# Kernel optimization log

Measured on AMD Instinct MI355X. Metric: run time of the kernel, lower is better.

Reference implementation:

```python
"""Hybrid conditioned decoder trunk: 4 interleaved layers (FoX forgetting attention / DeepSeek-V3 multi-head latent attention), each followed by a squared-ReLU MLP, with adaLN shift/scale/gate conditioning from a per-sequence vector c.

Inputs:
  x          (BATCH, SEQ, D_MODEL) float32 residual stream
  c          (BATCH, D_MODEL) float32 conditioning vector
  positions  (BATCH, SEQ) int32 absolute token positions (rotary for MLA heads)
  per-layer parameters (leading axis = layer or per-mixer-type layer index)
Output:
  (BATCH, SEQ, D_MODEL) final RMS-normalised hidden states.
"""
import jax, jax.numpy as jnp
from jax import lax

D_MODEL = 1024
BATCH = 16
SEQ = 2048
DEPTH = 4

N_MIXERS = 2
N_FOX = (DEPTH + 1) // 2
N_MLA = DEPTH // 2
FOX_HEADS = 16
FOX_HEAD_DIM = D_MODEL // FOX_HEADS
MLA_HEADS = 16
MLA_NOPE_DIM = D_MODEL // MLA_HEADS
MLA_ROPE_DIM = MLA_NOPE_DIM // 2
MLA_V_DIM = D_MODEL // MLA_HEADS
MLA_Q_RANK = D_MODEL // 4
MLA_KV_RANK = D_MODEL // 8
D_FF = 4 * D_MODEL
Q_BLOCK = 128
ROPE_THETA = 10000.0
NORM_EPS = 1e-6
N_MOD = 6


def rms_norm(x, g):
    x32 = x.astype(jnp.float32)
    y = x32 * lax.rsqrt(jnp.mean(x32 * x32, axis=-1, keepdims=True) + NORM_EPS)
    return y.astype(x.dtype) * g


def causal_block_attention(logits_fn, v):
    """Causal softmax attention swept over 128-query blocks.
    logits_fn(q0, q1) -> float32 logits (B, H, q1-q0, q1) for queries [q0,q1) vs keys [0,q1).
    v: (B, S, H, Dv). Returns (B, S, H, Dv)."""
    S = v.shape[1]
    outs = []
    for qb in range(S // Q_BLOCK):
        q0, q1 = qb * Q_BLOCK, (qb + 1) * Q_BLOCK
        logits = logits_fn(q0, q1)
        allowed = jnp.arange(q1)[None, :] <= jnp.arange(q0, q1)[:, None]
        logits = jnp.where(allowed, logits, -jnp.inf)
        p = jax.nn.softmax(logits, axis=-1).astype(v.dtype)
        outs.append(jnp.einsum('bhqk,bkhd->bqhd', p, v[:, :q1]))
    return jnp.concatenate(outs, axis=1)


def rope_cos_sin(positions, dim):
    inv_freq = ROPE_THETA ** (-jnp.arange(0, dim, 2, dtype=jnp.float32) / dim)
    ang = positions.astype(jnp.float32)[..., None] * inv_freq
    return jnp.cos(ang), jnp.sin(ang)


def apply_rope(x, cos, sin):
    half = x.shape[-1] // 2
    x1, x2 = x[..., :half], x[..., half:]
    cos = cos.astype(x.dtype)
    sin = sin.astype(x.dtype)
    return jnp.concatenate([x1 * cos - x2 * sin, x2 * cos + x1 * sin], axis=-1)


def fox_mixer(h, w_in, b_f, w_out):
    """Forgetting attention: logit[t,s] = q_t.k_s/sqrt(d) + sum_{s<j<=t} log f_j (per head)."""
    B, S, _ = h.shape
    proj = h @ w_in
    q = proj[..., :D_MODEL].reshape(B, S, FOX_HEADS, FOX_HEAD_DIM)
    k = proj[..., D_MODEL:2 * D_MODEL].reshape(B, S, FOX_HEADS, FOX_HEAD_DIM)
    v = proj[..., 2 * D_MODEL:3 * D_MODEL].reshape(B, S, FOX_HEADS, FOX_HEAD_DIM)
    log_f = jax.nn.log_sigmoid((proj[..., 3 * D_MODEL:] + b_f).astype(jnp.float32))
    F = jnp.cumsum(log_f, axis=1).transpose(0, 2, 1)
    scale = FOX_HEAD_DIM ** -0.5

    def logits_fn(q0, q1):
        s = jnp.einsum('bqhd,bkhd->bhqk', q[:, q0:q1], k[:, :q1],
                       preferred_element_type=jnp.float32)
        return s * scale + (F[:, :, q0:q1, None] - F[:, :, None, :q1])

    o = causal_block_attention(logits_fn, v)
    return o.reshape(B, S, D_MODEL) @ w_out


def mla_mixer(h, cos, sin, w_dq, q_norm_g, w_uq, w_dkv, kv_norm_g, w_ukv, w_out):
    """DeepSeek-V3 multi-head latent attention with low-rank q / kv and a decoupled shared rotary key."""
    B, S, _ = h.shape
    cq = rms_norm(h @ w_dq, q_norm_g)
    q = (cq @ w_uq).reshape(B, S, MLA_HEADS, MLA_NOPE_DIM + MLA_ROPE_DIM)
    q_nope = q[..., :MLA_NOPE_DIM]
    q_rope = apply_rope(q[..., MLA_NOPE_DIM:], cos[:, :, None, :], sin[:, :, None, :])
    dkv = h @ w_dkv
    ckv = rms_norm(dkv[..., :MLA_KV_RANK], kv_norm_g)
    k_rope = apply_rope(dkv[..., MLA_KV_RANK:], cos, sin)
    kv = (ckv @ w_ukv).reshape(B, S, MLA_HEADS, MLA_NOPE_DIM + MLA_V_DIM)
    k_nope = kv[..., :MLA_NOPE_DIM]
    v = kv[..., MLA_NOPE_DIM:]
    scale = (MLA_NOPE_DIM + MLA_ROPE_DIM) ** -0.5

    def logits_fn(q0, q1):
        s = jnp.einsum('bqhd,bkhd->bhqk', q_nope[:, q0:q1], k_nope[:, :q1],
                       preferred_element_type=jnp.float32)
        s = s + jnp.einsum('bqhd,bkd->bhqk', q_rope[:, q0:q1], k_rope[:, :q1],
                           preferred_element_type=jnp.float32)
        return s * scale

    o = causal_block_attention(logits_fn, v)
    return o.reshape(B, S, MLA_HEADS * MLA_V_DIM) @ w_out


def sq_relu_mlp(h, w1, w2):
    a = jax.nn.relu(h @ w1)
    return (a * a) @ w2


def setup_inputs(seed: int = 0) -> dict:
    key = jax.random.key(seed)
    ks = iter(jax.random.split(key, 32))
    D = D_MODEL

    def nrm(shape, fan_in, mult=1.0):
        return jax.random.normal(next(ks), shape, jnp.float32) * (mult * fan_in ** -0.5)

    def gain(shape):
        return 1.0 + 0.02 * jax.random.normal(next(ks), shape, jnp.float32)

    x = jax.random.normal(next(ks), (BATCH, SEQ, D), jnp.float32)
    c = jax.random.normal(next(ks), (BATCH, D), jnp.float32)
    offs = jax.random.randint(next(ks), (BATCH, 1), 0, 4096, dtype=jnp.int32)
    positions = (jnp.arange(SEQ, dtype=jnp.int32)[None, :] + offs).astype(jnp.int32)
    return {
        "x": x,
        "c": c,
        "positions": positions,
        "ada_w": nrm((DEPTH, D, N_MOD * D), D),
        "ada_b": 0.02 * jax.random.normal(next(ks), (DEPTH, N_MOD * D), jnp.float32),
        "norm_mix_g": gain((DEPTH, D)),
        "norm_mlp_g": gain((DEPTH, D)),
        "fox_w_in": nrm((N_FOX, D, 3 * D + FOX_HEADS), D),
        "fox_b_f": jax.random.uniform(next(ks), (N_FOX, FOX_HEADS), jnp.float32, 2.0, 6.0),
        "fox_w_out": nrm((N_FOX, D, D), D),
        "mla_w_dq": nrm((N_MLA, D, MLA_Q_RANK), D),
        "mla_q_norm_g": gain((N_MLA, MLA_Q_RANK)),
        "mla_w_uq": nrm((N_MLA, MLA_Q_RANK, MLA_HEADS * (MLA_NOPE_DIM + MLA_ROPE_DIM)), MLA_Q_RANK),
        "mla_w_dkv": nrm((N_MLA, D, MLA_KV_RANK + MLA_ROPE_DIM), D),
        "mla_kv_norm_g": gain((N_MLA, MLA_KV_RANK)),
        "mla_w_ukv": nrm((N_MLA, MLA_KV_RANK, MLA_HEADS * (MLA_NOPE_DIM + MLA_V_DIM)), MLA_KV_RANK),
        "mla_w_out": nrm((N_MLA, MLA_HEADS * MLA_V_DIM, D), MLA_HEADS * MLA_V_DIM),
        "mlp_w1": nrm((DEPTH, D, D_FF), D),
        "mlp_w2": nrm((DEPTH, D_FF, D), D_FF),
        "final_norm_g": gain((D,)),
    }


def reference(x, c, positions, ada_w, ada_b, norm_mix_g, norm_mlp_g,
              fox_w_in, fox_b_f, fox_w_out,
              mla_w_dq, mla_q_norm_g, mla_w_uq, mla_w_dkv, mla_kv_norm_g, mla_w_ukv, mla_w_out,
              mlp_w1, mlp_w2, final_norm_g):
    cos, sin = rope_cos_sin(positions, MLA_ROPE_DIM)
    c_act = jax.nn.silu(c)
    for i in range(DEPTH):
        mod = (c_act @ ada_w[i] + ada_b[i])[:, None, :]
        sh_m, sc_m, g_m, sh_f, sc_f, g_f = jnp.split(mod, N_MOD, axis=-1)
        h = rms_norm(x, norm_mix_g[i]) * (1 + sc_m) + sh_m
        j = i // N_MIXERS
        if i % N_MIXERS == 0:
            y = fox_mixer(h, fox_w_in[j], fox_b_f[j], fox_w_out[j])
        else:
            y = mla_mixer(h, cos, sin, mla_w_dq[j], mla_q_norm_g[j], mla_w_uq[j],
                          mla_w_dkv[j], mla_kv_norm_g[j], mla_w_ukv[j], mla_w_out[j])
        x = x + g_m * y
        h = rms_norm(x, norm_mlp_g[i]) * (1 + sc_f) + sh_f
        x = x + g_f * sq_relu_mlp(h, mlp_w1[i], mlp_w2[i])
    return rms_norm(x, final_norm_g)
```

## Files before the change

kernel.hip:

```cpp
#include <hip/hip_runtime.h>
#include <hip/hip_cooperative_groups.h>
#include <cstdio>
#include <cstdint>
namespace cg = cooperative_groups;
#define LAS __attribute__((address_space(3)))
typedef unsigned short bf16;
typedef short bf16x8 __attribute__((ext_vector_type(8)));
typedef short s16x4 __attribute__((ext_vector_type(4)));
typedef float f32x16 __attribute__((ext_vector_type(16)));
typedef float f32x4 __attribute__((ext_vector_type(4)));
typedef float f32x2 __attribute__((ext_vector_type(2)));
typedef unsigned u32x4 __attribute__((ext_vector_type(4)));
typedef unsigned u32x2 __attribute__((ext_vector_type(2)));

constexpr int NB = 16, SEQ = 2048, DM = 1024, NH = 16, FF = 4096, DEPTH = 4;
constexpr int M = NB * SEQ;
constexpr int NTHR = 512, NWAVE = 8;
constexpr float EPS = 1e-6f, LOG2E = 1.4426950408889634f;
constexpr size_t MiB = 1u << 20;
constexpr size_t WS_BIG = 0;
constexpr size_t WS_Q = 0, WS_K = 96 * MiB, WS_V = 192 * MiB;
constexpr size_t WS_H = 256 * MiB;
constexpr size_t WS_CQ = 320 * MiB, WS_CKV = 336 * MiB;
constexpr size_t WS_W = 344 * MiB;
constexpr size_t W_FOX = 0, W_FOX_STRIDE = 8 * MiB;
constexpr size_t W_MLA = 16 * MiB, W_MLA_STRIDE = 5 * MiB;
constexpr size_t W_MLP = 26 * MiB, W_MLP_STRIDE = 16 * MiB;
constexpr size_t WS_MOD = 436 * MiB;
constexpr size_t WS_CS = 438 * MiB;
constexpr size_t WS_LF = 442 * MiB;
constexpr size_t WS_SSQQ = 444 * MiB, WS_SSQKV = 445 * MiB;
constexpr size_t WS_END = 446 * MiB;
static_assert(WS_W + W_MLP + 4 * W_MLP_STRIDE <= WS_MOD, "weights fit");
constexpr int LDS_BYTES = 135168;

namespace pg8 {
#define PG8_LAS __attribute__((address_space(3)))
typedef unsigned short bf16_t;
typedef short bf16x8 __attribute__((ext_vector_type(8)));
typedef float f32x4 __attribute__((ext_vector_type(4)));
typedef unsigned u32x4 __attribute__((ext_vector_type(4)));
constexpr int BM = 256, BK = 64, HALF = 128, HTB = HALF * BK * 2  , STAGE_BYTES = 8 * HTB, NXCD = 8, WGM = 8;

__host__ __device__ __forceinline__ int lds_byte(int r, int c) { const int st = (r >> 4) * 2 + (c >> 5), rr = r & 15, cc = c & 31, ob = rr * 64 + cc * 2; return st * 1024 + (ob ^ (((ob >> 9) & 1) << 5)); }
__host__ __device__ __forceinline__ void stage_rc(int b, int& R, int& C) { const int st = b / 1024, sb = b % 1024, swz = sb ^ (((sb >> 9) & 1) << 5); R = (st >> 1) * 16 + swz / 64; C = (st & 1) * 32 + (swz % 64) / 2; }
__host__ __device__ __forceinline__ int perm32(int rho) { const int n = rho >> 4, i = rho & 15; return 8 * (i >> 2) + 4 * n + (i & 3); }

struct Unit { int pm, pn; };
struct Gemm { const bf16_t* A; const bf16_t* Bt; int M, N, K; };

struct StaticOrder {
    int nM, nN, nwg, G, c;
    __host__ __device__ void init(int M, int N, int G_, int c_) { nM = M / BM; nN = N / BM; nwg = nM * nN; G = G_; c = c_; }
    __host__ __device__ bool next(int i, Unit& u) const {
        const long L = (long)i * G + c; if (L >= nwg) return false;
        int wgid = (int)L; { const int q = nwg / NXCD, r = nwg % NXCD, xcd = wgid % NXCD, off = wgid / NXCD; wgid = (xcd < r ? xcd * (q + 1) : r * (q + 1) + (xcd - r) * q) + off; }
        const int nig = WGM * nN, gid = wgid / nig, fm = gid * WGM, gsz = (nM - fm) < WGM ? (nM - fm) : WGM;
        u.pm = fm + ((wgid % nig) % gsz); u.pn = (wgid % nig) / gsz; return true;
    }
    __device__ __forceinline__ void a_ready(const Unit&) const {}
    __device__ __forceinline__ void done(const Unit&) const {}
};

__device__ __forceinline__ unsigned cvt_pk_bf16(float lo, float hi) { unsigned r; asm volatile("v_cvt_pk_bf16_f32 %0, %1, %2" : "=v"(r) : "v"(lo), "v"(hi)); return r; }
typedef float f32x2 __attribute__((ext_vector_type(2)));
typedef unsigned u32x2 __attribute__((ext_vector_type(2)));
#define GAS __attribute__((address_space(1)))
typedef GAS bf16_t gbf16; typedef GAS float gf32; typedef GAS unsigned char gu8;
constexpr float RMS_EPS = 1e-6f;
__device__ __forceinline__ u32x4 pack8(const f32x4& v0, const f32x4& v1) { u32x4 w; w.x = cvt_pk_bf16(v0[0], v0[1]); w.y = cvt_pk_bf16(v0[2], v0[3]); w.z = cvt_pk_bf16(v1[0], v1[1]); w.w = cvt_pk_bf16(v1[2], v1[3]); return w; }
__device__ __forceinline__ u32x2 pack4(const f32x4& v) { u32x2 w; w.x = cvt_pk_bf16(v[0], v[1]); w.y = cvt_pk_bf16(v[2], v[3]); return w; }

struct EpiQkvFox {
    static constexpr bool PERM = true, AFTER_DRAIN = false;
    unsigned char* ws; float qscale;
    __device__ __forceinline__ void operator()(const f32x4 (&acc)[2][2][4][2], const Unit& u, int wr, int wc, int fr, int fq) const {
        gbf16* Q = (gbf16*)((gu8*)ws + WS_Q); gbf16* Kp = (gbf16*)((gu8*)ws + WS_K); gbf16* V = (gbf16*)((gu8*)ws + WS_V);
        const int row0 = u.pm * BM + wr * 64 + fr;
        const int t = u.pn >> 2;
        const int cin0 = (u.pn & 3) * BM + wc * 32 + 8 * fq;
        const float sc = (t == 0) ? qscale : 1.f;
#pragma unroll
        for (int ai = 0; ai < 2; ++ai)
#pragma unroll
            for (int m = 0; m < 4; ++m) { const unsigned row = (unsigned)(row0 + ai * HALF + m * 16);
#pragma unroll
                for (int bj = 0; bj < 2; ++bj) { const int cin = cin0 + bj * HALF;
                    gbf16* dst = (t == 2) ? (V + row * 1024 + cin) : ((t == 0 ? Q : Kp) + row * 1280 + (cin >> 6) * 80 + (cin & 63));
                    *(GAS u32x4*)dst = pack8(acc[ai][bj][m][0] * sc, acc[ai][bj][m][1] * sc); } }
    }
};
struct EpiRelu2 {
    static constexpr bool PERM = true, AFTER_DRAIN = false;
    unsigned char* ws;
    __device__ __forceinline__ void operator()(const f32x4 (&acc)[2][2][4][2], const Unit& u, int wr, int wc, int fr, int fq) const {
        gbf16* H = (gbf16*)((gu8*)ws + WS_BIG);
        const int row0 = u.pm * BM + wr * 64 + fr; const int col0 = u.pn * BM + wc * 32 + 8 * fq;
#pragma unroll
        for (int ai = 0; ai < 2; ++ai)
#pragma unroll
            for (int m = 0; m < 4; ++m) { gbf16* rowp = H + (unsigned)(row0 + ai * HALF + m * 16) * 4096u + (unsigned)col0;
#pragma unroll
                for (int bj = 0; bj < 2; ++bj) { f32x4 v0 = acc[ai][bj][m][0], v1 = acc[ai][bj][m][1];
#pragma unroll
                    for (int j = 0; j < 4; ++j) { const float a = fmaxf(v0[j], 0.f), b = fmaxf(v1[j], 0.f); v0[j] = a * a; v1[j] = b * b; }
                    *(GAS u32x4*)(rowp + bj * HALF) = pack8(v0, v1); } }
    }
};
struct EpiResid {
    static constexpr bool PERM = false, AFTER_DRAIN = false;
    const float* base_; float* out_; const float* gate_;
    __device__ __forceinline__ void operator()(const f32x4 (&acc)[2][2][4][2], const Unit& u, int wr, int wc, int fr, int fq) const {
        const gf32* base = (const gf32*)base_; gf32* out = (gf32*)out_; const gf32* gate = (const gf32*)gate_;
        const int row0 = u.pm * BM + wr * 64 + fr; const int col0 = u.pn * BM + wc * 32 + 4 * fq;
        const gf32* gp = gate + (size_t)(u.pm >> 3) * 6144 + col0;
        f32x4 gv[2][2];
#pragma unroll
        for (int bj = 0; bj < 2; ++bj)
#pragma unroll
            for (int n = 0; n < 2; ++n) gv[bj][n] = *(const GAS f32x4*)(gp + bj * HALF + n * 16);
#pragma unroll
        for (int ai = 0; ai < 2; ++ai)
#pragma unroll
            for (int m = 0; m < 4; ++m) { const unsigned off = (unsigned)(row0 + ai * HALF + m * 16) * 1024u + (unsigned)col0;
#pragma unroll
                for (int bj = 0; bj < 2; ++bj)
#pragma unroll
                    for (int n = 0; n < 2; ++n) { const f32x4 bs = *(const GAS f32x4*)(base + off + bj * HALF + n * 16);
                        *(GAS f32x4*)(out + off + bj * HALF + n * 16) = bs + gv[bj][n] * acc[ai][bj][m][n]; } }
    }
};
struct EpiMlaKv {
    static constexpr bool PERM = true, AFTER_DRAIN = false;
    unsigned char* ws;
    __device__ __forceinline__ void operator()(const f32x4 (&acc)[2][2][4][2], const Unit& u, int wr, int wc, int fr, int fq) const {
        const gf32* ssq = (const gf32*)((gu8*)ws + WS_SSQKV); gbf16* Kp = (gbf16*)((gu8*)ws + WS_K); gbf16* V = (gbf16*)((gu8*)ws + WS_V);
        const int row0 = u.pm * BM + wr * 64 + fr;
        const int t = u.pn >> 2; const int cin0 = (u.pn & 3) * BM + wc * 32 + 8 * fq;
#pragma unroll
        for (int ai = 0; ai < 2; ++ai)
#pragma unroll
            for (int m = 0; m < 4; ++m) { const unsigned row = (unsigned)(row0 + ai * HALF + m * 16);
                const f32x4 s4 = *(const GAS f32x4*)(ssq + row * 4);
                const float rs = __builtin_amdgcn_rsqf(((s4[0] + s4[1]) + (s4[2] + s4[3])) * (1.0f / 128.0f) + RMS_EPS);
#pragma unroll
                for (int bj = 0; bj < 2; ++bj) { const int cin = cin0 + bj * HALF;
                    gbf16* dst = t ? (V + row * 1024 + cin) : (Kp + row * 1536 + (cin >> 6) * 96 + (cin & 63));
                    *(GAS u32x4*)dst = pack8(acc[ai][bj][m][0] * rs, acc[ai][bj][m][1] * rs); }
                asm volatile("" ::: "memory"); }
    }
};
struct EpiMlaQ {
    static constexpr bool PERM = false, AFTER_DRAIN = false;
    unsigned char* ws; float qscale;
    __device__ __forceinline__ void operator()(const f32x4 (&acc)[2][2][4][2], const Unit& u, int wr, int wc, int fr, int fq) const {
        const gf32* ssq = (const gf32*)((gu8*)ws + WS_SSQQ); const gf32* cst = (const gf32*)((gu8*)ws + WS_CS); gbf16* Q = (gbf16*)((gu8*)ws + WS_Q);
        const int row0 = u.pm * BM + wr * 64 + fr;
#pragma unroll
        for (int ai = 0; ai < 2; ++ai)
#pragma unroll
            for (int m = 0; m < 4; ++m) { const unsigned row = (unsigned)(row0 + ai * HALF + m * 16);
                const f32x4 s4 = *(const GAS f32x4*)(ssq + row * 4);
                const float rs = qscale * __builtin_amdgcn_rsqf(((s4[0] + s4[1]) + (s4[2] + s4[3])) * (1.0f / 256.0f) + RMS_EPS);
                if (u.pn < 4) {
#pragma unroll
                    for (int bj = 0; bj < 2; ++bj)
#pragma unroll
                        for (int n = 0; n < 2; ++n) { const int cin = u.pn * BM + bj * HALF + wc * 32 + n * 16 + 4 * fq;
                            *(GAS u32x2*)(Q + row * 1536 + (cin >> 6) * 96 + (cin & 63)) = pack4(acc[ai][bj][m][n] * rs); }
                } else {
                    const f32x4 cs = *(const GAS f32x4*)(cst + row * 32 + 4 * fq), sn = *(const GAS f32x4*)(cst + row * 32 + 16 + 4 * fq);
#pragma unroll
                    for (int bj = 0; bj < 2; ++bj) { const int head = ((u.pn - 4) * BM + bj * HALF + wc * 32) >> 5;
                        const f32x4 x1 = acc[ai][bj][m][0] * rs, x2 = acc[ai][bj][m][1] * rs;
                        gbf16* dst = Q + row * 1536 + head * 96 + 64 + 4 * fq;
                        *(GAS u32x2*)dst = pack4(x1 * cs - x2 * sn); *(GAS u32x2*)(dst + 16) = pack4(x2 * cs + x1 * sn); }
                }
                asm volatile("" ::: "memory");
            }
    }
};
struct EpiMlaDown {
    static constexpr bool PERM = false, AFTER_DRAIN = false;
    unsigned char* ws;
    __device__ __forceinline__ void operator()(const f32x4 (&acc)[2][2][4][2], const Unit& u, int wr, int wc, int fr, int fq) const {
// ... 307 lines not shown
        for (int j = 0; j < 4; ++j) { v[j] = xr[64 * j]; ss += (v[j][0] * v[j][0] + v[j][1] * v[j][1]) + (v[j][2] * v[j][2] + v[j][3] * v[j][3]); }
        const float rstd = __builtin_amdgcn_rsqf(wave_sum(ss) * (1.0f / DM) + EPS);
        const f32x4* gp = (const f32x4*)g + lane;
#pragma unroll
        for (int j = 0; j < 4; ++j) xr[64 * j] = (v[j] * rstd) * gp[64 * j];
    }
}

__device__ __forceinline__ void fox_cumsum(const float* lf, bf16* Qb, bf16* Kb, LAS unsigned char* lds) {
    const int BID = obid(), GSZ = ogrid(); int tid_ = threadIdx.x; asm volatile("" : "+v"(tid_));
    const int tid = tid_, lane = tid & 63, wave = __builtin_amdgcn_readfirstlane(tid >> 6);
    LAS float* wtot = (LAS float*)lds;
    for (int bh = BID; bh < NB * NH; bh += GSZ) {
        const int b = bh >> 4, h = bh & 15; const int s0 = 4 * tid;
        float a[4];
#pragma unroll
        for (int i = 0; i < 4; ++i) a[i] = lf[((size_t)(b * SEQ + s0 + i)) * 16 + h];
        a[1] += a[0]; a[2] += a[1]; a[3] += a[2];
        float xs = a[3];
#pragma unroll
        for (int off = 1; off < 64; off <<= 1) { const float t = __shfl_up(xs, off); if (lane >= off) xs += t; }
        if (lane == 63) wtot[wave] = xs;
        __syncthreads();
        float base = 0.f;
#pragma unroll
        for (int w = 0; w < NWAVE; ++w) { const float t = wtot[w]; if (w < wave) base += t; }
        const float excl = xs - a[3] + base;
#pragma unroll
        for (int i = 0; i < 4; ++i) {
            const float F = (a[i] + excl) * LOG2E;
            const unsigned fh = f2bf(F); const float r1 = F - bf2f(fh); const unsigned fm = f2bf(r1); const float r2 = r1 - bf2f(fm); const unsigned fl = f2bf(r2);
            const size_t tok = (size_t)(b * SEQ + s0 + i);
            u32x4* qd = (u32x4*)(Qb + tok * 1280 + h * 80 + 64); u32x4* kd = (u32x4*)(Kb + tok * 1280 + h * 80 + 64);
            unsigned zz = 0u; asm volatile("" : "+v"(zz));
            qd[0] = (u32x4){0x3F803F80u, 0x3F80u | (fh << 16), fm | (fl << 16), zz}; qd[1] = (u32x4){zz, zz, zz, zz};
            kd[0] = (u32x4){(fh ^ 0x8000u) | ((fm ^ 0x8000u) << 16), (fl ^ 0x8000u) | (0x3F80u << 16), 0x3F803F80u, zz}; kd[1] = (u32x4){zz, zz, zz, zz};
        }
        __syncthreads();
    }
}

__device__ __forceinline__ int crow(int r, int hi) { return (r & 3) + 8 * (r >> 2) + 4 * hi; }
__device__ __forceinline__ unsigned cvtpk(float lo, float hi) { typedef __bf16 bf16x2_t __attribute__((ext_vector_type(2))); f32x2 v = {lo, hi}; bf16x2_t b = __builtin_convertvector(v, bf16x2_t); return __builtin_bit_cast(unsigned, b); }
typedef short v4i16_t __attribute__((ext_vector_type(4)));
__device__ __forceinline__ s16x4 vtr(const LAS unsigned char* p) { return __builtin_bit_cast(s16x4, __builtin_amdgcn_ds_read_tr16_b64_v4i16((LAS v4i16_t*)p)); }
#define MFMA32(a, b, c) __builtin_amdgcn_mfma_f32_32x32x16_bf16((a), (b), (c), 0, 0, 0)

template <int NKS>
__device__ __forceinline__ void attn_phase(LAS unsigned char* lds, const bf16* Q, const bf16* K, const bf16* V, bf16* O) {
    constexpr int QKD = 16 * NKS, QP = 16 * QKD, RS = QKD * 2 + 16, KCH = QKD / 8, NKC = 64 * KCH;
    constexpr int KB_BYTES = 64 * RS, L_K = 0, L_V = 2 * KB_BYTES, L_WS = L_V + 2 * 8192, L_ST = L_WS + NWAVE * 128;
    static_assert(L_ST + NWAVE * 4096 <= LDS_BYTES, "attention LDS");
    const int BID = obid(), GSZ = ogrid(); int tid_ = threadIdx.x; asm volatile("" : "+v"(tid_));
    const int tid = tid_, lane = tid & 63, r32 = lane & 31, hi = lane >> 5; const int wid = __builtin_amdgcn_readfirstlane(tid >> 6);
    LAS float* wsf = (LAS float*)(lds + L_WS) + wid * 32;
    LAS bf16* stg = (LAS bf16*)(lds + L_ST) + wid * 2048;
    const int kr0 = tid / KCH, kc0 = tid % KCH, kr1 = (tid + 512) / KCH, kc1 = (tid + 512) % KCH; const bool has1 = (tid + 512) < NKC;
    const int vr = tid >> 3, vc = tid & 7;
    const int kl0 = kr0 * RS + kc0 * 16, kl1 = kr1 * RS + kc1 * 16;
    const int vl = vr * 128 + ((((vc >> 2) ^ ((vr >> 1) & 1))) * 64) + (vc & 3) * 16;
    const int kfb = r32 * RS + hi * 16;
    const int i16 = lane & 15, qq = i16 >> 2, pp = i16 & 3, blk = (lane >> 4) & 1, swz = (qq >> 1) & 1;
    const int vfb0 = (4 * hi + qq) * 128 + 32 * blk + 8 * pp + swz * 64, vfb1 = (4 * hi + qq) * 128 + 32 * blk + 8 * pp + (swz ^ 1) * 64;
    for (int bh = BID; bh < NB * NH; bh += GSZ) {
        const int b = bh >> 4, h = bh & 15; const size_t rowbase = (size_t)b * SEQ;
        const bf16* Kh = K + rowbase * QP + h * QKD; const bf16* Vh = V + rowbase * DM + h * 64;
        for (int qi = 0; qi < SEQ / 256; ++qi) {
            const int qb = (SEQ / 256 - 1) - qi; const int q0 = qb * 256; const int NT = 4 * qb + 4; const int NTw = 4 * qb + (wid >> 1) + 1;
            const int qabs = q0 + wid * 32 + r32;
            const bf16* Qw = Q + (rowbase + qabs) * QP + h * QKD + hi * 8;
            bf16x8 qr[NKS];
#pragma unroll
            for (int ks = 0; ks < NKS; ++ks) qr[ks] = *(const bf16x8*)(Qw + ks * 16);
            u32x4 ka, kb2, va;
            ka = *(const u32x4*)(Kh + (size_t)kr0 * QP + kc0 * 8); if (has1) kb2 = *(const u32x4*)(Kh + (size_t)kr1 * QP + kc1 * 8);
            va = *(const u32x4*)(Vh + (size_t)vr * DM + vc * 8);
            *(LAS u32x4*)(lds + L_K + kl0) = ka; if (has1) *(LAS u32x4*)(lds + L_K + kl1) = kb2; *(LAS u32x4*)(lds + L_V + vl) = va;
            __syncthreads();
            float mrow = -1e30f, lrow = 0.f; f32x16 o0, o1;
#pragma unroll
            for (int i = 0; i < 16; ++i) { o0[i] = 0.f; o1[i] = 0.f; }
            for (int t = 0; t < NT; ++t) {
                const int buf = t & 1;
                const bool more = (t + 1 < NT);
                if (more) { const size_t ro = (size_t)(t + 1) * 64;
                    ka = *(const u32x4*)(Kh + (ro + kr0) * QP + kc0 * 8); if (has1) kb2 = *(const u32x4*)(Kh + (ro + kr1) * QP + kc1 * 8);
                    va = *(const u32x4*)(Vh + (ro + vr) * DM + vc * 8); }
                if (t < NTw) {
                    const LAS unsigned char* Kl = lds + L_K + buf * KB_BYTES + kfb; const LAS unsigned char* Vl = lds + L_V + buf * 8192;
                    f32x16 p0, p1;
#pragma unroll
                    for (int i = 0; i < 16; ++i) { p0[i] = 0.f; p1[i] = 0.f; }
#pragma unroll
                    for (int ks = 0; ks < NKS; ++ks) { const bf16x8 a0 = *(const LAS bf16x8*)(Kl + ks * 32), a1 = *(const LAS bf16x8*)(Kl + 32 * RS + ks * 32);
                        p0 = MFMA32(a0, qr[ks], p0); p1 = MFMA32(a1, qr[ks], p1); }
                    if (64 * t + 63 > q0 + wid * 32) {
                        const int kb0 = 64 * t + 4 * hi;
#pragma unroll
                        for (int i = 0; i < 16; ++i) { const int kv = kb0 + (i & 3) + 8 * (i >> 2); if (kv > qabs) p0[i] = -INFINITY; if (kv + 32 > qabs) p1[i] = -INFINITY; }
                    }
                    float rm = fmaxf(p0[0], p1[0]);
#pragma unroll
                    for (int i = 1; i < 16; ++i) rm = fmaxf(rm, fmaxf(p0[i], p1[i]));
                    rm = fmaxf(rm, __shfl_xor(rm, 32));
                    const float mn = fmaxf(mrow, rm); const float alpha = __builtin_amdgcn_exp2f(mrow - mn); mrow = mn;
                    float ls = 0.f;
#pragma unroll
                    for (int i = 0; i < 16; ++i) { p0[i] = __builtin_amdgcn_exp2f(p0[i] - mn); p1[i] = __builtin_amdgcn_exp2f(p1[i] - mn); ls += p0[i] + p1[i]; }
                    lrow = lrow * alpha + ls;
                    if (!__all(alpha == 1.0f)) {
                        if (hi == 0) wsf[r32] = alpha;
                        asm volatile("" ::: "memory");
#pragma unroll
                        for (int g4 = 0; g4 < 4; ++g4) { const f32x4 a = *(const LAS f32x4*)(wsf + 8 * g4 + 4 * hi);
#pragma unroll
                            for (int j = 0; j < 4; ++j) { o0[4 * g4 + j] *= a[j]; o1[4 * g4 + j] *= a[j]; } }
                    }
                    bf16x8 PA[4];
                    { u32x4 w;
                      w = (u32x4){cvtpk(p0[0], p0[1]), cvtpk(p0[2], p0[3]), cvtpk(p0[4], p0[5]), cvtpk(p0[6], p0[7])}; PA[0] = __builtin_bit_cast(bf16x8, w);
                      w = (u32x4){cvtpk(p0[8], p0[9]), cvtpk(p0[10], p0[11]), cvtpk(p0[12], p0[13]), cvtpk(p0[14], p0[15])}; PA[1] = __builtin_bit_cast(bf16x8, w);
                      w = (u32x4){cvtpk(p1[0], p1[1]), cvtpk(p1[2], p1[3]), cvtpk(p1[4], p1[5]), cvtpk(p1[6], p1[7])}; PA[2] = __builtin_bit_cast(bf16x8, w);
                      w = (u32x4){cvtpk(p1[8], p1[9]), cvtpk(p1[10], p1[11]), cvtpk(p1[12], p1[13]), cvtpk(p1[14], p1[15])}; PA[3] = __builtin_bit_cast(bf16x8, w); }
#pragma unroll
                    for (int kk = 0; kk < 4; ++kk) {
                        const s16x4 l0 = vtr(Vl + vfb0 + kk * 2048), h0 = vtr(Vl + vfb0 + kk * 2048 + 1024);
                        const s16x4 l1 = vtr(Vl + vfb1 + kk * 2048), h1 = vtr(Vl + vfb1 + kk * 2048 + 1024);
                        const bf16x8 b0 = (bf16x8){l0[0], l0[1], l0[2], l0[3], h0[0], h0[1], h0[2], h0[3]};
                        const bf16x8 b1 = (bf16x8){l1[0], l1[1], l1[2], l1[3], h1[0], h1[1], h1[2], h1[3]};
                        o0 = MFMA32(PA[kk], b0, o0); o1 = MFMA32(PA[kk], b1, o1);
                    }
                }
                if (more) { const int nb = buf ^ 1;
                    *(LAS u32x4*)(lds + L_K + nb * KB_BYTES + kl0) = ka; if (has1) *(LAS u32x4*)(lds + L_K + nb * KB_BYTES + kl1) = kb2; *(LAS u32x4*)(lds + L_V + nb * 8192 + vl) = va; }
                __syncthreads();
            }
            lrow += __shfl_xor(lrow, 32);
            if (hi == 0) wsf[r32] = 1.0f / lrow;
            asm volatile("" ::: "memory");
#pragma unroll
            for (int g4 = 0; g4 < 4; ++g4) { const f32x4 a = *(const LAS f32x4*)(wsf + 8 * g4 + 4 * hi);
#pragma unroll
                for (int j = 0; j < 4; ++j) { const int i = 4 * g4 + j; const int orow = crow(i, hi);
                    stg[orow * 64 + r32] = (bf16)f2bf(o0[i] * a[j]); stg[orow * 64 + 32 + r32] = (bf16)f2bf(o1[i] * a[j]); } }
            asm volatile("s_waitcnt lgkmcnt(0)" ::: "memory");
            bf16* Ow = O + (rowbase + q0 + wid * 32) * DM + h * 64;
#pragma unroll
            for (int i = 0; i < 4; ++i) { const int row = i * 8 + (lane >> 3), ch = lane & 7; const u32x4 v = *(const LAS u32x4*)(stg + row * 64 + ch * 8); *(u32x4*)(Ow + (size_t)row * DM + ch * 8) = v; }
            __syncthreads();
        }
    }
}

constexpr int PTR_OFF = 131072;
__device__ __forceinline__ const float* inptr(LAS unsigned char* lds, int i) {
    unsigned off = PTR_OFF + 8 * i; asm volatile("" : "+v"(off));
    const u32x2 v = *(const LAS u32x2*)(lds + off);
    const unsigned lo = __builtin_amdgcn_readfirstlane(v.x), hi = __builtin_amdgcn_readfirstlane(v.y);
    return (const float*)(((unsigned long long)hi << 32) | lo);
}
__global__ void __launch_bounds__(NTHR, 2) trunk_fwd(Params p) {
    extern __shared__ __attribute__((aligned(16))) unsigned char lds_raw[];
    LAS unsigned char* lds = (LAS unsigned char*)lds_raw;
    cg::grid_group grid = cg::this_grid();
#ifndef NO_PRO
    prologue(p, lds);
#endif
    if (threadIdx.x < 22) { const unsigned long long v = (threadIdx.x < 20) ? (unsigned long long)p.in[threadIdx.x < 20 ? threadIdx.x : 0] : (threadIdx.x == 20 ? (unsigned long long)p.out : (unsigned long long)p.ws);
        ((LAS unsigned long long*)(lds + PTR_OFF))[threadIdx.x] = v; }
    __syncthreads();
    grid.sync();
#define WSP ((unsigned char*)inptr(lds, 21))
#define XRES ((float*)inptr(lds, 20))
#pragma nounroll
    for (int l = 0; l < DEPTH; ++l) {
        const int j = l >> 1; const bool fox = (l & 1) == 0;
#ifndef NO_NORM
        { unsigned char* ws = WSP; const float* modl = (const float*)(ws + WS_MOD) + (size_t)l * 16 * 6144;
          norm_phase((l == 0) ? inptr(lds, I_X) : XRES, inptr(lds, I_GMIX) + l * DM, modl + 0, modl + 1024, (bf16*)(ws + WS_H), fox, inptr(lds, I_FWIN) + (size_t)j * DM * 3088, inptr(lds, I_FBF) + j * 16, (float*)(ws + WS_LF), lds); }
#endif
        grid.sync();
        if (fox) {
#ifndef NO_CUM
            { unsigned char* ws = WSP; fox_cumsum((const float*)(ws + WS_LF), (bf16*)(ws + WS_Q), (bf16*)(ws + WS_K), lds); }
#endif
#ifndef NO_G1F
            { unsigned char* ws = WSP; const bf16* WinT = (const bf16*)(ws + WS_W + W_FOX + (size_t)j * W_FOX_STRIDE);
              pg8::Gemm g{(const bf16*)(ws + WS_H), WinT, M, 3072, DM}; pg8::StaticOrder S; S.init(M, 3072, ogrid(), obid());
              pg8::EpiQkvFox E{ws, 0.125f * LOG2E};
              pg8::gemm_phase<pg8::EpiQkvFox, pg8::StaticOrder, true, true>(lds, g, S, E); }
#endif
            grid.sync();
#ifndef NO_ATT5
            { unsigned char* ws = WSP; attn_phase<5>(lds, (const bf16*)(ws + WS_Q), (const bf16*)(ws + WS_K), (const bf16*)(ws + WS_V), (bf16*)(ws + WS_H)); }
#endif
            grid.sync();
        } else {
#ifndef NO_GD
            { unsigned char* ws = WSP; const bf16* WdT = (const bf16*)(ws + WS_W + W_MLA + (size_t)j * W_MLA_STRIDE);
              pg8::Gemm g{(const bf16*)(ws + WS_H), WdT, M, 512, DM}; pg8::StaticOrder S; S.init(M, 512, ogrid(), obid());
              pg8::EpiMlaDown E{ws};
              pg8::gemm_phase<pg8::EpiMlaDown, pg8::StaticOrder, true, true>(lds, g, S, E); }
#endif
            grid.sync();
#ifndef NO_GQ
            { unsigned char* ws = WSP; const bf16* WuqT = (const bf16*)(ws + WS_W + W_MLA + (size_t)j * W_MLA_STRIDE) + (size_t)512 * 1024;
              int Kq = 256; asm volatile("" : "+s"(Kq));
              pg8::Gemm g{(const bf16*)(ws + WS_CQ), WuqT, M, 1536, Kq}; pg8::StaticOrder S; S.init(M, 1536, ogrid(), obid());
              pg8::EpiMlaQ E{ws, 0.10206207261596575f * LOG2E};
              pg8::gemm_phase<pg8::EpiMlaQ, pg8::StaticOrder, true, true>(lds, g, S, E); }
#endif
#ifndef NO_GKV
            { unsigned char* ws = WSP; const bf16* WukvT = (const bf16*)(ws + WS_W + W_MLA + (size_t)j * W_MLA_STRIDE) + (size_t)512 * 1024 + (size_t)1536 * 256;
              int Kkv = 128; asm volatile("" : "+s"(Kkv));
              pg8::Gemm g{(const bf16*)(ws + WS_CKV), WukvT, M, 2048, Kkv}; pg8::StaticOrder S; S.init(M, 2048, ogrid(), obid());
              pg8::EpiMlaKv E{ws};
              pg8::gemm_phase<pg8::EpiMlaKv, pg8::StaticOrder, true, true>(lds, g, S, E); }
#endif
            grid.sync();
#ifndef NO_ATT6
            { unsigned char* ws = WSP; attn_phase<6>(lds, (const bf16*)(ws + WS_Q), (const bf16*)(ws + WS_K), (const bf16*)(ws + WS_V), (bf16*)(ws + WS_H)); }
#endif
            grid.sync();
        }
#ifndef NO_GO
        { unsigned char* ws = WSP; const float* modl = (const float*)(ws + WS_MOD) + (size_t)l * 16 * 6144;
          const bf16* WoutT = fox ? (const bf16*)(ws + WS_W + W_FOX + (size_t)j * W_FOX_STRIDE) + (size_t)3072 * DM : (const bf16*)(ws + WS_W + W_MLA + (size_t)j * W_MLA_STRIDE + 3 * MiB);
          float* xres = XRES;
          pg8::Gemm g{(const bf16*)(ws + WS_H), WoutT, M, DM, DM}; pg8::StaticOrder S; S.init(M, DM, ogrid(), obid());
          pg8::EpiResid E{(l == 0) ? inptr(lds, I_X) : xres, xres, modl + 2048};
          pg8::gemm_phase<pg8::EpiResid, pg8::StaticOrder, true, true>(lds, g, S, E); }
#endif
        grid.sync();
#ifndef NO_NORM2
        { unsigned char* ws = WSP; const float* modl = (const float*)(ws + WS_MOD) + (size_t)l * 16 * 6144;
          norm_phase(XRES, inptr(lds, I_GMLP) + l * DM, modl + 3072, modl + 4096, (bf16*)(ws + WS_H), false, nullptr, nullptr, nullptr, lds); }
#endif
        grid.sync();
#ifndef NO_GU
        { unsigned char* ws = WSP; const bf16* W1T = (const bf16*)(ws + WS_W + W_MLP + (size_t)l * W_MLP_STRIDE);
          pg8::Gemm g{(const bf16*)(ws + WS_H), W1T, M, FF, DM}; pg8::StaticOrder S; S.init(M, FF, ogrid(), obid());
          pg8::EpiRelu2 E{ws};
          pg8::gemm_phase<pg8::EpiRelu2, pg8::StaticOrder, true, true>(lds, g, S, E); }
#endif
        grid.sync();
#ifndef NO_GDN
        { unsigned char* ws = WSP; const float* modl = (const float*)(ws + WS_MOD) + (size_t)l * 16 * 6144;
          const bf16* W2T = (const bf16*)(ws + WS_W + W_MLP + (size_t)l * W_MLP_STRIDE) + (size_t)FF * DM;
          float* xres = XRES;
          pg8::Gemm g{(const bf16*)(ws + WS_BIG), W2T, M, DM, FF}; pg8::StaticOrder S; S.init(M, DM, ogrid(), obid());
          pg8::EpiResid E{xres, xres, modl + 5120};
          pg8::gemm_phase<pg8::EpiResid, pg8::StaticOrder, true, true>(lds, g, S, E); }
#endif
        grid.sync();
    }
    final_norm(XRES, inptr(lds, I_GFIN));
}

extern "C" void kernel_launch(void* const* d_in, const int* in_sizes, int n_in, void* d_out, int out_size, void* d_ws, size_t ws_size, hipStream_t stream) {
    static int grid = 0;
    if (grid == 0) {
        if (n_in != 20 || in_sizes[0] != M * DM || out_size != M * DM || ws_size < WS_END) { fprintf(stderr, "kernel_launch: unexpected shapes (n_in %d, in0 %d, out %d, ws %zu)\n", n_in, n_in > 0 ? in_sizes[0] : -1, out_size, ws_size); grid = -1; return; }
        int dev = 0, cus = 0, per_cu = 0;
        if (hipGetDevice(&dev) != hipSuccess || hipDeviceGetAttribute(&cus, hipDeviceAttributeMultiprocessorCount, dev) != hipSuccess) { fprintf(stderr, "kernel_launch: device query failed\n"); grid = -1; return; }
        if (hipFuncSetAttribute((const void*)trunk_fwd, hipFuncAttributeMaxDynamicSharedMemorySize, LDS_BYTES) != hipSuccess) { fprintf(stderr, "kernel_launch: hipFuncSetAttribute failed\n"); grid = -1; return; }
        if (hipOccupancyMaxActiveBlocksPerMultiprocessor(&per_cu, (const void*)trunk_fwd, NTHR, LDS_BYTES) != hipSuccess || per_cu < 1) { fprintf(stderr, "kernel_launch: occupancy query gave %d\n", per_cu); per_cu = 1; }
        (void)hipGetLastError();
        grid = cus * per_cu;
    }
    if (grid < 0) return;
    Params prm{};
    for (int i = 0; i < 20; ++i) prm.in[i] = (const float*)d_in[i];
    prm.out = (float*)d_out; prm.ws = (unsigned char*)d_ws;
    void* args[] = {&prm};
    hipError_t e = hipLaunchCooperativeKernel((const void*)trunk_fwd, dim3(grid), dim3(NTHR), args, LDS_BYTES, stream);
    if (e != hipSuccess) fprintf(stderr, "kernel_launch: cooperative launch failed: %s (grid %d)\n", hipGetErrorString(e), grid);
}
```

Before: 5.950 ms.

## Replace cooperative grid.sync with hierarchical per-XCD atomic barrier

Swaps every grid-wide cooperative-groups sync in the layer loop for a custom two-level barrier. Blocks first arrive on a per-XCD counter, and one representative per XCD then synchronises on a top-level counter before releasing its local blocks. The aim is to cut cross-die atomic traffic and the latency of the roughly 30 grid barriers per forward. It adds a control region in the workspace, spin loops with a timeout escape, and hand-written acquire/release fences, so a mistake in memory ordering could cause races. Probe macros for double syncs and duplicated attention are included but off by default.

```diff
diff --git a/kernel.hip b/kernel.hip
--- a/kernel.hip
+++ b/kernel.hip
@@ -30,7 +30,8 @@
 constexpr size_t WS_CS = 438 * MiB;
 constexpr size_t WS_LF = 442 * MiB;
 constexpr size_t WS_SSQQ = 444 * MiB, WS_SSQKV = 445 * MiB;
-constexpr size_t WS_END = 446 * MiB;
+constexpr size_t WS_CTL = 446 * MiB;
+constexpr size_t WS_END = 447 * MiB;
 static_assert(WS_W + W_MLP + 4 * W_MLP_STRIDE <= WS_MOD, "weights fit");
 constexpr int LDS_BYTES = 135168;
 
@@ -644,6 +645,74 @@
     }
 }
 
+#define XB_TMO      128
+#define XB_XCNT(j)  (256  + 64 * (j))
+#define XB_XSUB(j)  (1280 + 64 * (j))
+#define XB_XGEN(j)  (2304 + 64 * (j))
+#define XB_TOP      3328
+#define XB_TOPGEN   3392
+#define XCD_BAR_WORDS 3456
+#define XB_SPIN_CAP (1u << 18)
+
+__device__ __forceinline__ unsigned xb_ld(unsigned* p)              { return __hip_atomic_load(p, __ATOMIC_RELAXED, __HIP_MEMORY_SCOPE_AGENT); }
+__device__ __forceinline__ unsigned xb_add(unsigned* p, unsigned v) { return __hip_atomic_fetch_add(p, v, __ATOMIC_RELAXED, __HIP_MEMORY_SCOPE_AGENT); }
+__device__ __forceinline__ unsigned xb_xcc_id() { return (unsigned)__builtin_amdgcn_s_getreg((3 << 11) | 20) & 0xFu; }
+#define XB_SPIN(cond, bar) do { unsigned _sp = 0; while (cond) { __builtin_amdgcn_s_sleep(1); \
+    if ((++_sp & 255u) == 0u) { if (xb_ld(&(bar)[XB_TMO])) break; if (_sp > XB_SPIN_CAP) { atomicAdd(&(bar)[XB_TMO], 1u); break; } } } } while (0)
+
+struct XcdBarrier {
+    unsigned* bar; unsigned x;
+    volatile LAS unsigned* st;
+};
+
+__device__ __forceinline__ XcdBarrier xcd_barrier_post(unsigned* bar, volatile LAS unsigned* st) {
+    XcdBarrier b; b.bar = bar; b.x = xb_xcc_id(); b.st = st;
+    if (threadIdx.x == 0) (void)xb_add(&bar[XB_XCNT(b.x)], 1u);
+    return b;
+}
+__device__ __forceinline__ void xcd_barrier_complete(unsigned* bar, unsigned x, unsigned& nloc, unsigned& nx) {
+    const unsigned G = gridDim.x * gridDim.y * gridDim.z;
+    unsigned sum, cnt, mine, sp = 0u;
+    for (;;) {
+        sum = 0u; cnt = 0u; mine = 0u;
+#pragma unroll
+        for (unsigned j = 0; j < 16; ++j) { const unsigned c = xb_ld(&bar[XB_XCNT(j)]); sum += c; cnt += (c > 0u) ? 1u : 0u; mine = (j == x) ? c : mine; }
+        if (sum == G) break;
+        __builtin_amdgcn_s_sleep(1);
+        if ((++sp & 255u) == 0u) { if (xb_ld(&bar[XB_TMO])) break; if (sp > XB_SPIN_CAP) { atomicAdd(&bar[XB_TMO], 1u); break; } }
+    }
+    nloc = mine > 0u ? mine : 1u; nx = cnt > 0u ? cnt : 1u;
+}
+
+__device__ __forceinline__ void xcd_barrier(const XcdBarrier& b) {
+    asm volatile("s_waitcnt vmcnt(0)" ::: "memory");
+    __syncthreads();
+    if (threadIdx.x == 0) {
+        unsigned* bar = b.bar;
+        __builtin_amdgcn_s_waitcnt(0);
+        unsigned nloc = b.st[0], nx = b.st[1];
+        if (nloc == 0u) { xcd_barrier_complete(bar, b.x, nloc, nx); b.st[0] = nloc; b.st[1] = nx; }
+        const unsigned old = xb_add(&bar[XB_XSUB(b.x)], 1u);
+        const unsigned gen = old / nloc;
+        if (old + 1u == (gen + 1u) * nloc) {
+            __builtin_amdgcn_fence(__ATOMIC_RELEASE, "agent");
+            asm volatile("s_waitcnt vmcnt(0)" ::: "memory");
+            const unsigned og = xb_add(&bar[XB_TOP], 1u);
+            const unsigned tg = og / nx;
+            if (og + 1u == (tg + 1u) * nx) xb_add(&bar[XB_TOPGEN], 1u);
+            else XB_SPIN(xb_ld(&bar[XB_TOPGEN]) == tg, bar);
+            __builtin_amdgcn_fence(__ATOMIC_ACQUIRE, "agent");
+            xb_add(&bar[XB_XGEN(b.x)], 1u);
+            asm volatile("s_waitcnt vmcnt(0)" ::: "memory");
+        } else {
+            XB_SPIN(xb_ld(&bar[XB_XGEN(b.x)]) == gen, bar);
+            __builtin_amdgcn_fence(__ATOMIC_ACQUIRE, "agent");
+            asm volatile("s_waitcnt vmcnt(0)" ::: "memory");
+        }
+    }
+    __syncthreads();
+}
+
 constexpr int PTR_OFF = 131072;
 __device__ __forceinline__ const float* inptr(LAS unsigned char* lds, int i) {
     unsigned off = PTR_OFF + 8 * i; asm volatile("" : "+v"(off));
@@ -660,8 +729,16 @@
 #endif
     if (threadIdx.x < 22) { const unsigned long long v = (threadIdx.x < 20) ? (unsigned long long)p.in[threadIdx.x < 20 ? threadIdx.x : 0] : (threadIdx.x == 20 ? (unsigned long long)p.out : (unsigned long long)p.ws);
         ((LAS unsigned long long*)(lds + PTR_OFF))[threadIdx.x] = v; }
+    if (threadIdx.x < 2) ((volatile LAS unsigned*)(lds + PTR_OFF + 256))[threadIdx.x] = 0u;
+    if (blockIdx.x == 0) { unsigned* bw = (unsigned*)(p.ws + WS_CTL); for (int i = threadIdx.x; i < XCD_BAR_WORDS; i += NTHR) __hip_atomic_store(bw + i, 0u, __ATOMIC_RELAXED, __HIP_MEMORY_SCOPE_AGENT); }
     __syncthreads();
     grid.sync();
+    const XcdBarrier bar = xcd_barrier_post((unsigned*)(p.ws + WS_CTL), (volatile LAS unsigned*)(lds + PTR_OFF + 256));
+#ifdef PROBE_SYNC2
+#define GSYNC() do { xcd_barrier(bar); xcd_barrier(bar); } while (0)
+#else
+#define GSYNC() xcd_barrier(bar)
+#endif
 #define WSP ((unsigned char*)inptr(lds, 21))
 #define XRES ((float*)inptr(lds, 20))
 #pragma nounroll
@@ -671,7 +748,7 @@
         { unsigned char* ws = WSP; const float* modl = (const float*)(ws + WS_MOD) + (size_t)l * 16 * 6144;
           norm_phase((l == 0) ? inptr(lds, I_X) : XRES, inptr(lds, I_GMIX) + l * DM, modl + 0, modl + 1024, (bf16*)(ws + WS_H), fox, inptr(lds, I_FWIN) + (size_t)j * DM * 3088, inptr(lds, I_FBF) + j * 16, (float*)(ws + WS_LF), lds); }
 #endif
-        grid.sync();
+        GSYNC();
         if (fox) {
 #ifndef NO_CUM
             { unsigned char* ws = WSP; fox_cumsum((const float*)(ws + WS_LF), (bf16*)(ws + WS_Q), (bf16*)(ws + WS_K), lds); }
@@ -682,11 +759,14 @@
               pg8::EpiQkvFox E{ws, 0.125f * LOG2E};
               pg8::gemm_phase<pg8::EpiQkvFox, pg8::StaticOrder, true, true>(lds, g, S, E); }
 #endif
-            grid.sync();
+            GSYNC();
 #ifndef NO_ATT5
             { unsigned char* ws = WSP; attn_phase<5>(lds, (const bf16*)(ws + WS_Q), (const bf16*)(ws + WS_K), (const bf16*)(ws + WS_V), (bf16*)(ws + WS_H)); }
-#endif
-            grid.sync();
+#ifdef PROBE_ATT2
+            { unsigned char* ws = WSP; attn_phase<5>(lds, (const bf16*)(ws + WS_Q), (const bf16*)(ws + WS_K), (const bf16*)(ws + WS_V), (bf16*)(ws + WS_H)); }
+#endif
+#endif
+            GSYNC();
         } else {
 #ifndef NO_GD
             { unsigned char* ws = WSP; const bf16* WdT = (const bf16*)(ws + WS_W + W_MLA + (size_t)j * W_MLA_STRIDE);
@@ -694,7 +774,7 @@
               pg8::EpiMlaDown E{ws};
               pg8::gemm_phase<pg8::EpiMlaDown, pg8::StaticOrder, true, true>(lds, g, S, E); }
 #endif
-            grid.sync();
+            GSYNC();
 #ifndef NO_GQ
             { unsigned char* ws = WSP; const bf16* WuqT = (const bf16*)(ws + WS_W + W_MLA + (size_t)j * W_MLA_STRIDE) + (size_t)512 * 1024;
               int Kq = 256; asm volatile("" : "+s"(Kq));
@@ -709,11 +789,14 @@
               pg8::EpiMlaKv E{ws};
               pg8::gemm_phase<pg8::EpiMlaKv, pg8::StaticOrder, true, true>(lds, g, S, E); }
 #endif
-            grid.sync();
+            GSYNC();
 #ifndef NO_ATT6
             { unsigned char* ws = WSP; attn_phase<6>(lds, (const bf16*)(ws + WS_Q), (const bf16*)(ws + WS_K), (const bf16*)(ws + WS_V), (bf16*)(ws + WS_H)); }
-#endif
-            grid.sync();
+#ifdef PROBE_ATT2
+            { unsigned char* ws = WSP; attn_phase<6>(lds, (const bf16*)(ws + WS_Q), (const bf16*)(ws + WS_K), (const bf16*)(ws + WS_V), (bf16*)(ws + WS_H)); }
+#endif
+#endif
+            GSYNC();
         }
 #ifndef NO_GO
         { unsigned char* ws = WSP; const float* modl = (const float*)(ws + WS_MOD) + (size_t)l * 16 * 6144;
@@ -723,19 +806,19 @@
           pg8::EpiResid E{(l == 0) ? inptr(lds, I_X) : xres, xres, modl + 2048};
           pg8::gemm_phase<pg8::EpiResid, pg8::StaticOrder, true, true>(lds, g, S, E); }
 #endif
-        grid.sync();
+        GSYNC();
 #ifndef NO_NORM2
         { unsigned char* ws = WSP; const float* modl = (const float*)(ws + WS_MOD) + (size_t)l * 16 * 6144;
           norm_phase(XRES, inptr(lds, I_GMLP) + l * DM, modl + 3072, modl + 4096, (bf16*)(ws + WS_H), false, nullptr, nullptr, nullptr, lds); }
 #endif
-        grid.sync();
+        GSYNC();
 #ifndef NO_GU
         { unsigned char* ws = WSP; const bf16* W1T = (const bf16*)(ws + WS_W + W_MLP + (size_t)l * W_MLP_STRIDE);
           pg8::Gemm g{(const bf16*)(ws + WS_H), W1T, M, FF, DM}; pg8::StaticOrder S; S.init(M, FF, ogrid(), obid());
           pg8::EpiRelu2 E{ws};
           pg8::gemm_phase<pg8::EpiRelu2, pg8::StaticOrder, true, true>(lds, g, S, E); }
 #endif
-        grid.sync();
+        GSYNC();
 #ifndef NO_GDN
         { unsigned char* ws = WSP; const float* modl = (const float*)(ws + WS_MOD) + (size_t)l * 16 * 6144;
           const bf16* W2T = (const bf16*)(ws + WS_W + W_MLP + (size_t)l * W_MLP_STRIDE) + (size_t)FF * DM;
@@ -744,7 +827,7 @@
           pg8::EpiResid E{xres, xres, modl + 5120};
           pg8::gemm_phase<pg8::EpiResid, pg8::StaticOrder, true, true>(lds, g, S, E); }
 #endif
-        grid.sync();
+        GSYNC();
     }
     final_norm(XRES, inptr(lds, I_GFIN));
 }
```

Measured after the change: 5.404 ms. -9.2%, faster.
